# Kernel tuning notes

Measured on AMD Instinct MI355X. Metric: run time of the kernel, lower is better.

The kernel has to match this reference:

```python
"""Hybrid decoder layer (Hymba-style parallel head groups) with adaLN conditioning.

One layer:
  mod = SiLU(c) @ W_ada + b_ada -> (shift1, scale1, gate1, shift2, scale2, gate2)
  h   = RMSNorm(x) * (1 + scale1) + shift1
  u   = h @ W_in  (single combined projection; columns split among head groups)
    conv group (1024 ch):  y_conv = B * causal_depthwise_conv3(C * H)
    NSA group (8 heads x 128, 2 kv heads): compressed / selected / sliding-window
        branches, each with its own K/V columns, combined by sigmoid gates
  x   = x + gate1 * ([RMSNorm(y_conv) | RMSNorm(y_nsa)] @ W_out)
  h   = RMSNorm(x) * (1 + scale2) + shift2
  x   = x + gate2 * (relu(h @ W1)^2 @ W2)
Output: RMSNorm(x).
Inputs: x (BATCH, SEQ, D_MODEL), c (BATCH, D_MODEL), per-layer weights stacked on a
leading DEPTH axis. Output: (BATCH, SEQ, D_MODEL).
"""
import jax, jax.numpy as jnp
from jax import lax
import numpy as np

D_MODEL = 2048
BATCH = 4
SEQ = 8192
DEPTH = 1

D_MIX = D_MODEL
D_CONV = D_MIX // 2
CONV_WIDTH = 3
N_HEADS = 8
HEAD_DIM = 128
D_ATTN = N_HEADS * HEAD_DIM
N_KV_HEADS = 2
GQA_GROUP = N_HEADS // N_KV_HEADS
D_KV = N_KV_HEADS * HEAD_DIM
N_BRANCH = 3
CMP_LEN = 32
CMP_STRIDE = 16
CMP_HIDDEN = 256
SLC_LEN = 64
N_SLC = 16
WINDOW = 512
Q_BLOCK = 128
ROPE_THETA = 10000.0
D_FF = 4 * D_MODEL
EPS = 1e-6
FORCE_BONUS = 1e4
D_IN = 3 * D_CONV + D_ATTN + 2 * N_BRANCH * D_KV + N_BRANCH * N_HEADS


def rms_norm(x, g):
    xf = x.astype(jnp.float32)
    y = xf * lax.rsqrt(jnp.mean(xf * xf, axis=-1, keepdims=True) + EPS)
    return (y * g.astype(jnp.float32)).astype(x.dtype)


def modulate(h, shift, scale):
    return h * (1 + scale[:, None, :]) + shift[:, None, :]


def rope_tables(seq):
    inv = ROPE_THETA ** (-jnp.arange(0, HEAD_DIM, 2, dtype=jnp.float32) / HEAD_DIM)
    ang = jnp.arange(seq, dtype=jnp.float32)[:, None] * inv[None, :]
    return jnp.cos(ang), jnp.sin(ang)


def apply_rope(x, cos, sin):
    xf = x.astype(jnp.float32)
    x1, x2 = jnp.split(xf, 2, axis=-1)
    c = cos[:, None, :]
    s = sin[:, None, :]
    return jnp.concatenate([x1 * c - x2 * s, x2 * c + x1 * s], axis=-1).astype(x.dtype)


def masked_softmax(s, mask):
    s = jnp.where(mask, s, jnp.finfo(jnp.float32).min)
    p = jax.nn.softmax(s, axis=-1)
    return jnp.where(mask, p, 0.0)


def split_points():
    sizes = [D_CONV, D_CONV, D_CONV, D_ATTN] + [D_KV] * (2 * N_BRANCH) + [N_BRANCH * N_HEADS]
    return [int(v) for v in np.cumsum(sizes)[:-1]]


def short_conv_mixer(u_b, u_c, u_h, conv_w, conv_b):
    v = u_c * u_h
    S = v.shape[1]
    vp = jnp.pad(v, ((0, 0), (CONV_WIDTH - 1, 0), (0, 0)))
    z = conv_b + sum(conv_w[k] * vp[:, k:k + S] for k in range(CONV_WIDTH))
    return u_b * z


def compress(kv, pe, w1, w2):
    S = kv.shape[2]
    n_cmp = (S - CMP_LEN) // CMP_STRIDE + 1
    idx = jnp.arange(n_cmp)[:, None] * CMP_STRIDE + jnp.arange(CMP_LEN)[None, :]
    blocks = kv[:, :, idx, :] + pe
    flat = blocks.reshape(blocks.shape[:3] + (CMP_LEN * HEAD_DIM,))
    return jax.nn.gelu(flat @ w1) @ w2


def nsa_attention(q, k_cmp, v_cmp, k_slc, v_slc, k_win, v_win, gates):
    B, _, S, _ = q.shape
    n_cmp = k_cmp.shape[2]
    n_slc = S // SLC_LEN
    top = min(N_SLC, n_slc)
    n_qb = S // Q_BLOCK
    scale = HEAD_DIM ** -0.5
    cmp_end = jnp.arange(n_cmp) * CMP_STRIDE + CMP_LEN - 1
    ci = jnp.arange(n_cmp)[:, None]
    sj = jnp.arange(n_slc)[None, :]
    cmp_to_slc = ((ci * CMP_STRIDE <= sj * SLC_LEN + SLC_LEN - 1)
                  & (ci * CMP_STRIDE + CMP_LEN - 1 >= sj * SLC_LEN)).astype(jnp.float32)
    k_blocks = k_slc.reshape(B, N_KV_HEADS, n_slc, SLC_LEN, HEAD_DIM)
    v_blocks = v_slc.reshape(B, N_KV_HEADS, n_slc, SLC_LEN, HEAD_DIM)
    pad = ((0, 0), (0, 0), (WINDOW, 0), (0, 0))
    k_wp = jnp.pad(k_win, pad)
    v_wp = jnp.pad(v_win, pad)
    bi = jnp.arange(B)[:, None, None, None]
    gi = jnp.arange(N_KV_HEADS)[None, :, None, None]
    blk_ids = jnp.arange(n_slc)[None, :]
    in_blk = jnp.arange(SLC_LEN)

    def one_block(qb):
        qs = qb * Q_BLOCK
        t = qs + jnp.arange(Q_BLOCK)
        qbk = lax.dynamic_slice_in_dim(q, qs, Q_BLOCK, axis=2).reshape(
            B, N_KV_HEADS, GQA_GROUP, Q_BLOCK, HEAD_DIM)
        s = jnp.einsum('bgrqd,bgnd->bgrqn', qbk, k_cmp).astype(jnp.float32) * scale
        p_cmp = masked_softmax(s, cmp_end[None, :] <= t[:, None])
        o_cmp = jnp.einsum('bgrqn,bgnd->bgrqd', p_cmp.astype(v_cmp.dtype), v_cmp)
        imp = jnp.einsum('bgrqn,nj->bgqj', p_cmp, cmp_to_slc)
        cur = (t // SLC_LEN)[:, None]
        valid = blk_ids * SLC_LEN <= t[:, None]
        forced = (blk_ids == 0) | (blk_ids == cur) | (blk_ids == cur - 1)
        score = jnp.where(valid, imp + jnp.where(forced, FORCE_BONUS, 0.0), -1.0)
        _, sel = lax.top_k(score, top)
        k_sel = k_blocks[bi, gi, sel].reshape(B, N_KV_HEADS, Q_BLOCK, top * SLC_LEN, HEAD_DIM)
        v_sel = v_blocks[bi, gi, sel].reshape(B, N_KV_HEADS, Q_BLOCK, top * SLC_LEN, HEAD_DIM)
        pos = (sel[..., None] * SLC_LEN + in_blk).reshape(B, N_KV_HEADS, Q_BLOCK, top * SLC_LEN)
        s = jnp.einsum('bgrqd,bgqkd->bgrqk', qbk, k_sel).astype(jnp.float32) * scale
        p = masked_softmax(s, (pos <= t[:, None])[:, :, None])
        o_slc = jnp.einsum('bgrqk,bgqkd->bgrqd', p.astype(v_sel.dtype), v_sel)
        kw = lax.dynamic_slice_in_dim(k_wp, qs, WINDOW + Q_BLOCK, axis=2)
        vw = lax.dynamic_slice_in_dim(v_wp, qs, WINDOW + Q_BLOCK, axis=2)
        kpos = (qs - WINDOW + jnp.arange(WINDOW + Q_BLOCK))[None, :]
        wmask = (kpos >= 0) & (kpos <= t[:, None]) & (kpos > t[:, None] - WINDOW)
        s = jnp.einsum('bgrqd,bgkd->bgrqk', qbk, kw).astype(jnp.float32) * scale
        p = masked_softmax(s, wmask)
        o_win = jnp.einsum('bgrqk,bgkd->bgrqd', p.astype(vw.dtype), vw)
        g = lax.dynamic_slice_in_dim(gates, qs, Q_BLOCK, axis=1).reshape(
            B, Q_BLOCK, N_KV_HEADS, GQA_GROUP, N_BRANCH).transpose(0, 2, 3, 1, 4)
        return g[..., 0:1] * o_cmp + g[..., 1:2] * o_slc + g[..., 2:3] * o_win

    out = lax.map(one_block, jnp.arange(n_qb))
    return out.transpose(1, 0, 4, 2, 3, 5).reshape(B, S, D_ATTN)


def setup_inputs(seed: int = 0) -> dict:
    key = jax.random.key(seed)
    ks = jax.random.split(key, 24)
    f32 = jnp.float32

    def nrm(k, shape, s):
        return jax.random.normal(k, shape, f32) * s

    L = DEPTH
    return {
        "x": nrm(ks[0], (BATCH, SEQ, D_MODEL), 1.0),
        "c": nrm(ks[1], (BATCH, D_MODEL), 1.0),
        "w_ada": nrm(ks[2], (L, D_MODEL, 6 * D_MODEL), 0.5 * D_MODEL ** -0.5),
        "b_ada": nrm(ks[3], (L, 6 * D_MODEL), 0.02),
        "norm1_g": 1.0 + nrm(ks[4], (L, D_MODEL), 0.02),
        "w_in": nrm(ks[5], (L, D_MODEL, D_IN), D_MODEL ** -0.5),
        "conv_w": nrm(ks[6], (L, CONV_WIDTH, D_CONV), CONV_WIDTH ** -0.5),
        "conv_b": nrm(ks[7], (L, D_CONV), 0.02),
        "cmp_pe_k": nrm(ks[8], (L, CMP_LEN, HEAD_DIM), 0.1),
        "cmp_pe_v": nrm(ks[9], (L, CMP_LEN, HEAD_DIM), 0.1),
        "cmp_w1_k": nrm(ks[10], (L, CMP_LEN * HEAD_DIM, CMP_HIDDEN), (CMP_LEN * HEAD_DIM) ** -0.5),
        "cmp_w2_k": nrm(ks[11], (L, CMP_HIDDEN, HEAD_DIM), CMP_HIDDEN ** -0.5),
        "cmp_w1_v": nrm(ks[12], (L, CMP_LEN * HEAD_DIM, CMP_HIDDEN), (CMP_LEN * HEAD_DIM) ** -0.5),
        "cmp_w2_v": nrm(ks[13], (L, CMP_HIDDEN, HEAD_DIM), CMP_HIDDEN ** -0.5),
        "gnorm_conv_g": 1.0 + nrm(ks[14], (L, D_CONV), 0.02),
        "gnorm_attn_g": 1.0 + nrm(ks[15], (L, D_ATTN), 0.02),
        "w_out": nrm(ks[16], (L, D_MIX, D_MODEL), D_MIX ** -0.5),
        "norm2_g": 1.0 + nrm(ks[17], (L, D_MODEL), 0.02),
        "w_ff1": nrm(ks[18], (L, D_MODEL, D_FF), D_MODEL ** -0.5),
        "w_ff2": nrm(ks[19], (L, D_FF, D_MODEL), D_FF ** -0.5),
        "normf_g": 1.0 + nrm(ks[20], (D_MODEL,), 0.02),
    }


def reference(x, c, w_ada, b_ada, norm1_g, w_in, conv_w, conv_b, cmp_pe_k, cmp_pe_v,
              cmp_w1_k, cmp_w2_k, cmp_w1_v, cmp_w2_v, gnorm_conv_g, gnorm_attn_g,
              w_out, norm2_g, w_ff1, w_ff2, normf_g):
    B, S, _ = x.shape
    cos, sin = rope_tables(S)
    mod_all = jnp.einsum('bd,ldm->lbm', jax.nn.silu(c), w_ada) + b_ada[:, None, :]
    cuts = split_points()

    def kv_heads(t, rope):
        t = t.reshape(B, S, N_KV_HEADS, HEAD_DIM)
        if rope:
            t = apply_rope(t, cos, sin)
        return t.transpose(0, 2, 1, 3)

    for l in range(DEPTH):
        sh1, sc1, g1, sh2, sc2, g2 = jnp.split(mod_all[l], 6, axis=-1)
        h = modulate(rms_norm(x, norm1_g[l]), sh1, sc1)
        u = h @ w_in[l]
        u_b, u_c, u_h, q, kc, vc, ksl, vsl, kwn, vwn, gl = jnp.split(u, cuts, axis=-1)
        y_conv = short_conv_mixer(u_b, u_c, u_h, conv_w[l], conv_b[l])
        q = apply_rope(q.reshape(B, S, N_HEADS, HEAD_DIM), cos, sin).transpose(0, 2, 1, 3)
        k_cmp = compress(kv_heads(kc, True), cmp_pe_k[l], cmp_w1_k[l], cmp_w2_k[l])
        v_cmp = compress(kv_heads(vc, False), cmp_pe_v[l], cmp_w1_v[l], cmp_w2_v[l])
        gates = jax.nn.sigmoid(gl.astype(jnp.float32)).astype(x.dtype).reshape(
            B, S, N_HEADS, N_BRANCH)
        y_attn = nsa_attention(q, k_cmp, v_cmp, kv_heads(ksl, True), kv_heads(vsl, False),
                               kv_heads(kwn, True), kv_heads(vwn, False), gates)
        mixed = jnp.concatenate([rms_norm(y_conv, gnorm_conv_g[l]),
                                 rms_norm(y_attn, gnorm_attn_g[l])], axis=-1)
        x = x + g1[:, None, :] * (mixed @ w_out[l])
        h = modulate(rms_norm(x, norm2_g[l]), sh2, sc2)
        x = x + g2[:, None, :] * (jnp.square(jax.nn.relu(h @ w_ff1[l])) @ w_ff2[l])
    return rms_norm(x, normf_g)
```

## Files before the change

kernel.hip:

```cpp
#include <hip/hip_runtime.h>
#include <hip/hip_cooperative_groups.h>
#include <cstdint>
#include <cstdio>
namespace cg = cooperative_groups;


#define LAS __attribute__((address_space(3)))
typedef _Float16 h16;
typedef _Float16 half8 __attribute__((ext_vector_type(8)));
typedef _Float16 half4 __attribute__((ext_vector_type(4)));
typedef _Float16 half2v __attribute__((ext_vector_type(2)));
typedef float f32x4 __attribute__((ext_vector_type(4)));
typedef float f32x2 __attribute__((ext_vector_type(2)));
typedef unsigned u32x4 __attribute__((ext_vector_type(4)));
typedef unsigned u32x2 __attribute__((ext_vector_type(2)));

constexpr int NB = 4, SEQ = 8192, NT = NB * SEQ, DM = 2048, DIN = 5656, DINP = 5888, DFF = 8192;
constexpr int OFF_UB = 0, OFF_UC = 1024, OFF_UH = 2048, OFF_Q = 3072, OFF_KC = 4096, OFF_VC = 4352, OFF_KS = 4608, OFF_VS = 4864,
              OFF_KW = 5120, OFF_VW = 5376, OFF_GL = 5632;
constexpr float EPS = 1e-6f;
constexpr int NTHR = 512;
constexpr int LDS_BYTES = 136 * 1024;

constexpr size_t WS_BAR   = 0;
constexpr size_t WS_BAR_BYTES = 16384;
constexpr size_t WS_MOD   = 16384;
constexpr size_t WS_B1P   = WS_MOD + (size_t)4 * 12288 * 4;
constexpr size_t WS_WIN   = WS_B1P + (size_t)2 * 32 * 256 * 4;
constexpr size_t WS_WOUT  = WS_WIN + (size_t)DINP * DM * 2;
constexpr size_t WS_W1    = WS_WOUT + (size_t)DM * DM * 2;
constexpr size_t WS_W2    = WS_W1 + (size_t)DFF * DM * 2;
constexpr size_t WS_CW1K  = WS_W2 + (size_t)DFF * DM * 2;
constexpr size_t WS_CW1V  = WS_CW1K + (size_t)256 * 4096 * 2;
constexpr size_t WS_CW2K  = WS_CW1V + (size_t)256 * 4096 * 2;
constexpr size_t WS_CW2V  = WS_CW2K + (size_t)128 * 256 * 2;
constexpr size_t WS_KCMP  = WS_CW2V + (size_t)128 * 256 * 2;
constexpr size_t WS_VCMP  = WS_KCMP + (size_t)8 * 512 * 128 * 2;
constexpr size_t WS_H     = WS_VCMP + (size_t)8 * 512 * 128 * 2;
constexpr size_t WS_BIG   = WS_H + (size_t)NT * DM * 2;
constexpr size_t WS_U     = WS_BIG;
constexpr size_t WS_YACC  = WS_U + (size_t)NT * DINP * 2;
constexpr size_t WS_HID   = WS_BIG;
constexpr size_t WS_END   = WS_BIG + (size_t)NT * DFF * 2;
static_assert(WS_YACC + (size_t)NT * 1024 * 4 <= WS_END, "ws map");
static_assert(WS_END <= (size_t)1073741824, "ws map fits 4x largest tensor");
static_assert(WS_WIN % 256 == 0 && WS_H % 256 == 0 && WS_BIG % 256 == 0 && WS_YACC % 256 == 0, "alignment");

namespace pg8 {
constexpr int BM = 256, BK = 64, HALF = 128, HTB = HALF * BK * 2, STAGE_BYTES = 8 * HTB, NXCD = 8, WGM = 8;
__host__ __device__ __forceinline__ int lds_byte(int r, int c) { const int st = (r >> 4) * 2 + (c >> 5), rr = r & 15, cc = c & 31, ob = rr * 64 + cc * 2; return st * 1024 + (ob ^ (((ob >> 9) & 1) << 5)); }
__host__ __device__ __forceinline__ void stage_rc(int b, int& R, int& C) { const int st = b / 1024, sb = b % 1024, swz = sb ^ (((sb >> 9) & 1) << 5); R = (st >> 1) * 16 + swz / 64; C = (st & 1) * 32 + (swz % 64) / 2; }
__host__ __device__ __forceinline__ int perm32(int rho) { const int n = rho >> 4, i = rho & 15; return 8 * (i >> 2) + 4 * n + (i & 3); }

struct Unit { int pm, pn; };
struct Gemm { const h16* A; const h16* Bt; int M, N, K; };

struct StaticOrder {
    int nM, nN, nwg, G, c;
    __host__ __device__ void init(int M, int N, int G_, int c_) { nM = M / BM; nN = N / BM; nwg = nM * nN; G = G_; c = c_; }
    __host__ __device__ bool next(int i, Unit& u) const {
        const long L = (long)i * G + c; if (L >= nwg) return false;
        int wgid = (int)L; { const int q = nwg / NXCD, r = nwg % NXCD, xcd = wgid % NXCD, off = wgid / NXCD; wgid = (xcd < r ? xcd * (q + 1) : r * (q + 1) + (xcd - r) * q) + off; }
        const int nig = WGM * nN, gid = wgid / nig, fm = gid * WGM, gsz = (nM - fm) < WGM ? (nM - fm) : WGM;
        u.pm = fm + ((wgid % nig) % gsz); u.pn = (wgid % nig) / gsz; return true;
    }
    __device__ __forceinline__ void a_ready(const Unit&) const {}
    __device__ __forceinline__ void done(const Unit&) const {}
};

__device__ __forceinline__ unsigned pk_h2(float lo, float hi) { half2v v; v.x = (h16)lo; v.y = (h16)hi; return __builtin_bit_cast(unsigned, v); }
__device__ __forceinline__ unsigned pk_bf2(float lo, float hi) { unsigned r; asm("v_cvt_pk_bf16_f32 %0, %1, %2" : "=v"(r) : "v"(lo), "v"(hi)); return r; }
template <bool BF> __device__ __forceinline__ unsigned pk2(float lo, float hi) { return BF ? pk_bf2(lo, hi) : pk_h2(lo, hi); }
typedef short bfx8 __attribute__((ext_vector_type(8)));

template <int ACT, bool BF = false> struct EpiF16 {
    static constexpr bool PERM = true, AFTER_DRAIN = false;
    h16* O; int ldc;
    __device__ __forceinline__ void operator()(const f32x4 (&acc)[2][2][4][2], const Unit& u, int wr, int wc, int fr, int fq) const {
        const int row0 = u.pm * BM + wr * 64 + fr; const int col0 = u.pn * BM + wc * 32 + 8 * fq;
#pragma unroll
        for (int ai = 0; ai < 2; ++ai)
#pragma unroll
            for (int m = 0; m < 4; ++m) { h16* rowp = O + (size_t)(row0 + ai * HALF + m * 16) * ldc + col0;
#pragma unroll
                for (int bj = 0; bj < 2; ++bj) { f32x4 v0 = acc[ai][bj][m][0], v1 = acc[ai][bj][m][1];
                    if (ACT == 1) {
#pragma unroll
                        for (int j = 0; j < 4; ++j) { const float a = fmaxf(v0[j], 0.f), b = fmaxf(v1[j], 0.f); v0[j] = a * a; v1[j] = b * b; } }
                    u32x4 w; w.x = pk2<BF>(v0[0], v0[1]); w.y = pk2<BF>(v0[2], v0[3]); w.z = pk2<BF>(v1[0], v1[1]); w.w = pk2<BF>(v1[2], v1[3]);
                    *(u32x4*)(rowp + bj * HALF) = w; } }
    }
};
struct EpiRes {
    static constexpr bool PERM = false, AFTER_DRAIN = false;
    const float* base; float* out; const float* gate; int gate_ld;
    __device__ __forceinline__ void operator()(const f32x4 (&acc)[2][2][4][2], const Unit& u, int wr, int wc, int fr, int fq) const {
        const int row0 = u.pm * BM + wr * 64 + fr, col0 = u.pn * BM + wc * 32 + 4 * fq; const int b = (u.pm * BM) / SEQ;
        f32x4 gv[2][2];
#pragma unroll
        for (int bj = 0; bj < 2; ++bj)
#pragma unroll
            for (int n = 0; n < 2; ++n) gv[bj][n] = *(const f32x4*)(gate + (size_t)b * gate_ld + col0 + bj * HALF + n * 16);
#pragma unroll
        for (int ai = 0; ai < 2; ++ai)
#pragma unroll
            for (int m = 0; m < 4; ++m) { const size_t ro = (size_t)(row0 + ai * HALF + m * 16) * DM + col0;
#pragma unroll
                for (int bj = 0; bj < 2; ++bj)
#pragma unroll
                    for (int n = 0; n < 2; ++n) { const f32x4 bv = *(const f32x4*)(base + ro + bj * HALF + n * 16);
                        *(f32x4*)(out + ro + bj * HALF + n * 16) = bv + gv[bj][n] * acc[ai][bj][m][n]; } }
    }
};

template <bool BF16, class Epi, class Sched, bool ALIGN_EPI = true, bool SP2 = true>
__device__ __forceinline__ void gemm_phase(LAS unsigned char* lds, const Gemm g, const Sched& S, const Epi& E) {
    const int tid = threadIdx.x, wid = __builtin_amdgcn_readfirstlane(tid >> 6), lane = tid & 63, wr = wid >> 2, wc = wid & 3, fr = lane & 15, fq = lane >> 4;
    const int K = g.K, nt = K / BK;
    unsigned voffA[2], voffB[2];
#pragma unroll
    for (int i = 0; i < 2; ++i) { int R, C; stage_rc(tid * 16 + i * 8192, R, C); const int Rb = Epi::PERM ? ((R & ~31) + perm32(R & 31)) : R;
        voffA[i] = (unsigned)(R * K + C) * 2u; voffB[i] = (unsigned)(Rb * K + C) * 2u; }
    const size_t kstep = (size_t)(BK * 2);
    const size_t hstep = (size_t)HALF * K * 2;
    const size_t tstep = 2 * hstep;
    const unsigned ldsw = (unsigned)wid * 1024u;
    const int aoff = lds_byte(wr * 64 + fr, fq * 8), boff = lds_byte(wc * 32 + fr, fq * 8);
#define PG8_SA(b, h) (((b) * 2 + (h)) * HTB)
#define PG8_SB(b, h) ((4 + (b) * 2 + (h)) * HTB)
#define PG8_STAGE(bufoff, gbase, voff) do { _Pragma("unroll") for (int _i = 0; _i < 2; ++_i) \
        __builtin_amdgcn_global_load_lds((const unsigned*)((const char*)(gbase) + (voff)[_i]), (LAS unsigned*)(lds + (bufoff) + ldsw + _i * 8192), 16, 0, 0); } while (0)
#define PG8_LDA(dst, b, h) do { _Pragma("unroll") for (int m = 0; m < 4; ++m) _Pragma("unroll") for (int k = 0; k < 2; ++k) dst[m][k] = *(const LAS half8*)(lds + PG8_SA(b, h) + aoff + m * 2048 + k * 1024); } while (0)
#define PG8_LDB(dst, b, h) do { _Pragma("unroll") for (int n = 0; n < 2; ++n) _Pragma("unroll") for (int k = 0; k < 2; ++k) dst[n][k] = *(const LAS half8*)(lds + PG8_SB(b, h) + boff + n * 2048 + k * 1024); } while (0)
#define PG8_MMA(ai, bj, At, Bt) do { __builtin_amdgcn_s_setprio(1); _Pragma("unroll") for (int m = 0; m < 4; ++m) _Pragma("unroll") for (int n = 0; n < 2; ++n) _Pragma("unroll") for (int k = 0; k < 2; ++k) \
        acc[ai][bj][m][n] = BF16 ? __builtin_amdgcn_mfma_f32_16x16x32_bf16(__builtin_bit_cast(bfx8, Bt[n][k]), __builtin_bit_cast(bfx8, At[m][k]), acc[ai][bj][m][n], 0, 0, 0) \
                                 : __builtin_amdgcn_mfma_f32_16x16x32_f16(Bt[n][k], At[m][k], acc[ai][bj][m][n], 0, 0, 0); __builtin_amdgcn_s_setprio(0); } while (0)
#define PG8_WAIT_V(n) asm volatile("s_waitcnt vmcnt(" #n ")" ::: "memory")
#define PG8_WAIT_L(n) asm volatile("s_waitcnt lgkmcnt(" #n ")" ::: "memory")
#define PG8_BAR __builtin_amdgcn_s_barrier()
#define PG8_SCHED __builtin_amdgcn_sched_barrier(0)
    Unit cur, nxt; int ui = 0;
    if (!S.next(0, cur)) return;
    f32x4 acc[2][2][4][2];
#pragma unroll
// ... 115 lines not shown
#pragma unroll
      for (int i = 0; i < 8; ++i) { const int k = kt * 64 + r + 8 * i, n = ntl * 256 + 4 * c4;
          v[i] = (f32x4){0.f, 0.f, 0.f, 0.f}; if (n < N) v[i] = *(const f32x4*)(W + (size_t)k * N + n); }
#pragma unroll
      for (int i = 0; i < 8; ++i) *(LAS f32x4*)(scr + (r + 8 * i) * 260 + 4 * c4) = v[i]; }
    __syncthreads();
    { const int n = tid >> 1, hf = tid & 1;
      if (ntl * 256 + n < Nout) {
#pragma unroll
          for (int q = 0; q < 4; ++q) { float f[8];
#pragma unroll
              for (int j = 0; j < 8; ++j) f[j] = scr[(32 * hf + 8 * q + j) * 260 + n];
              u32x4 o;
              if (bf) { o.x = pg8::pk_bf2(f[0], f[1]); o.y = pg8::pk_bf2(f[2], f[3]); o.z = pg8::pk_bf2(f[4], f[5]); o.w = pg8::pk_bf2(f[6], f[7]); }
              else    { o.x = pg8::pk_h2(f[0], f[1]);  o.y = pg8::pk_h2(f[2], f[3]);  o.z = pg8::pk_h2(f[4], f[5]);  o.w = pg8::pk_h2(f[6], f[7]); }
              *(u32x4*)(Wt + (size_t)(ntl * 256 + n) * K + kt * 64 + 32 * hf + 8 * q) = o; } } }
    __syncthreads();
}

__device__ __forceinline__ void p0_prologue(const Ptrs& P, LAS unsigned char* lds, int G, int bid) {
    const int tid = threadIdx.x;
    LAS float* scr = (LAS float*)lds;
    unsigned char* ws = P.ws;
    for (int it = bid; it < P0_ITEMS; it += G) {
        if (it < P0_ADA) {
            LAS float* sc = scr;
            LAS float* red = scr + 8192;
            const float* c = P.in[1];
            for (int i = tid; i < 8192; i += NTHR) { const float v = c[i]; sc[i] = v / (1.f + __expf(-v)); }
            __syncthreads();
            const int cl = tid & 15, kg = tid >> 4;
            f32x4 a0 = {0, 0, 0, 0}, a1 = a0, a2 = a0, a3 = a0;
            const float* W = P.in[2] + 64 * it + 4 * cl;
#pragma unroll 4
            for (int k = kg; k < 2048; k += 32) { const f32x4 w = *(const f32x4*)(W + (size_t)k * 12288);
                a0 += sc[k] * w; a1 += sc[2048 + k] * w; a2 += sc[4096 + k] * w; a3 += sc[6144 + k] * w; }
#pragma unroll
            for (int j = 0; j < 4; ++j) { red[(kg * 4 + 0) * 64 + 4 * cl + j] = a0[j]; red[(kg * 4 + 1) * 64 + 4 * cl + j] = a1[j];
                red[(kg * 4 + 2) * 64 + 4 * cl + j] = a2[j]; red[(kg * 4 + 3) * 64 + 4 * cl + j] = a3[j]; }
            __syncthreads();
            if (tid < 256) { const int b = tid >> 6, col = tid & 63; float s = 0.f;
                for (int q = 0; q < 32; ++q) s += red[(q * 4 + b) * 64 + col];
                ((float*)(ws + WS_MOD))[b * 12288 + 64 * it + col] = s + P.in[3][64 * it + col]; }
            __syncthreads();
        } else if (it < P0_OFF_TWIN) {
            const int q = it - P0_OFF_B1, kv = q >> 5, part = q & 31;
            const float* pe = P.in[8 + kv]; const float* W1 = P.in[kv ? 12 : 10];
            const int col = tid & 255, kh = tid >> 8; float s = 0.f;
            for (int k = 128 * part + 64 * kh; k < 128 * part + 64 * kh + 64; ++k) s += pe[k] * W1[(size_t)k * 256 + col];
            scr[tid] = s; __syncthreads();
            if (tid < 256) ((float*)(ws + WS_B1P))[(kv * 32 + part) * 256 + tid] = scr[tid] + scr[tid + 256];
            __syncthreads();
        } else if (it < P0_OFF_TWOUT) transpose_tile(P.in[5], DM, DIN, DINP, (h16*)(ws + WS_WIN), it - P0_OFF_TWIN, scr, tid);
        else if (it < P0_OFF_TW1)     transpose_tile(P.in[16], DM, DM, DM, (h16*)(ws + WS_WOUT), it - P0_OFF_TWOUT, scr, tid, true);
        else if (it < P0_OFF_TW2)     transpose_tile(P.in[18], DM, DFF, DFF, (h16*)(ws + WS_W1), it - P0_OFF_TW1, scr, tid, true);
        else if (it < P0_OFF_TC1K)    transpose_tile(P.in[19], DFF, DM, DM, (h16*)(ws + WS_W2), it - P0_OFF_TW2, scr, tid, true);
        else if (it < P0_OFF_TC1V)    transpose_tile(P.in[10], 4096, 256, 256, (h16*)(ws + WS_CW1K), it - P0_OFF_TC1K, scr, tid);
        else if (it < P0_OFF_TC2K)    transpose_tile(P.in[12], 4096, 256, 256, (h16*)(ws + WS_CW1V), it - P0_OFF_TC1V, scr, tid);
        else if (it < P0_OFF_TC2V)    transpose_tile(P.in[11], 256, 128, 128, (h16*)(ws + WS_CW2K), it - P0_OFF_TC2K, scr, tid);
        else                          transpose_tile(P.in[13], 256, 128, 128, (h16*)(ws + WS_CW2V), it - P0_OFF_TC2V, scr, tid);
    }
}

template <bool BF> __device__ __forceinline__ void norm_mod_rows(const float* __restrict__ X, const float* __restrict__ gw, const float* __restrict__ mod, int sh_off, int sc_off,
                                              h16* __restrict__ H, int G, int bid) {
    const int lane = threadIdx.x & 63, wave = threadIdx.x >> 6;
    for (int r = bid * 8 + wave; r < NT; r += G * 8) {
        const int b = r >> 13; const float* xr = X + (size_t)r * DM; f32x4 v[8]; float ss = 0.f;
#pragma unroll
        for (int i = 0; i < 8; ++i) { v[i] = *(const f32x4*)(xr + 4 * (lane + 64 * i)); ss += v[i][0] * v[i][0] + v[i][1] * v[i][1] + v[i][2] * v[i][2] + v[i][3] * v[i][3]; }
        ss = wave_sum(ss); const float rstd = rsqrtf(ss * (1.f / DM) + EPS);
        const float* mb = mod + (size_t)b * 12288;
#pragma unroll
        for (int i = 0; i < 8; ++i) { const int c = 4 * (lane + 64 * i);
            const f32x4 g = *(const f32x4*)(gw + c), sh = *(const f32x4*)(mb + sh_off + c), sc = *(const f32x4*)(mb + sc_off + c);
            const f32x4 o = (v[i] * rstd) * g * (1.f + sc) + sh;
            u32x2 w; w.x = pg8::pk2<BF>(o[0], o[1]); w.y = pg8::pk2<BF>(o[2], o[3]);
            *(u32x2*)(H + (size_t)r * DM + c) = w; }
    }
}
__device__ __forceinline__ void final_norm_rows(float* __restrict__ X, const float* __restrict__ gw, int G, int bid) {
    const int lane = threadIdx.x & 63, wave = threadIdx.x >> 6;
    for (int r = bid * 8 + wave; r < NT; r += G * 8) {
        float* xr = X + (size_t)r * DM; f32x4 v[8]; float ss = 0.f;
#pragma unroll
        for (int i = 0; i < 8; ++i) { v[i] = *(const f32x4*)(xr + 4 * (lane + 64 * i)); ss += v[i][0] * v[i][0] + v[i][1] * v[i][1] + v[i][2] * v[i][2] + v[i][3] * v[i][3]; }
        ss = wave_sum(ss); const float rstd = rsqrtf(ss * (1.f / DM) + EPS);
#pragma unroll
        for (int i = 0; i < 8; ++i) { const int c = 4 * (lane + 64 * i); const f32x4 g = *(const f32x4*)(gw + c); *(f32x4*)(xr + c) = (v[i] * rstd) * g; }
    }
}

__device__ __forceinline__ void post_u_rows(const Ptrs& P, int G, int bid) {
    const int lane = threadIdx.x & 63, wave = threadIdx.x >> 6;
    h16* U = (h16*)(P.ws + WS_U); h16* MIX = (h16*)(P.ws + WS_H);
    const float* cw = P.in[6]; const float* cb = P.in[7]; const float* gcv = P.in[14];
    const int hsel = lane >> 3, c8 = lane & 7;
    float inv[8];
#pragma unroll
    for (int e = 0; e < 8; ++e) inv[e] = (float)exp2(-(double)(8 * c8 + e) * (13.287712379549449 / 64.0));
    float wcb[16], wc0[16], wc1[16], wc2[16], wg[16];
#pragma unroll
    for (int hf = 0; hf < 2; ++hf)
#pragma unroll
        for (int j = 0; j < 8; ++j) { const int ch = 512 * hf + 8 * lane + j; wcb[8 * hf + j] = cb[ch]; wc0[8 * hf + j] = cw[ch]; wc1[8 * hf + j] = cw[1024 + ch]; wc2[8 * hf + j] = cw[2048 + ch]; wg[8 * hf + j] = gcv[ch]; }
    for (int r = bid * 8 + wave; r < NT; r += G * 8) {
        const int pos = r & (SEQ - 1); h16* u = U + (size_t)r * DINP;
        float cs[8], sn[8];
#pragma unroll
        for (int e = 0; e < 8; ++e) { const float ang = (float)pos * inv[e];
            double rev = (double)ang * 0.15915494309189535; rev -= __builtin_rint(rev);
            const float rf = (float)rev; cs[e] = __builtin_amdgcn_cosf(rf); sn[e] = __builtin_amdgcn_sinf(rf); }
#pragma unroll
        for (int rd = 0; rd < 2; ++rd) {
            const int base = rd == 0 ? OFF_Q + 128 * hsel : (hsel < 2 ? OFF_KC + 128 * hsel : (hsel < 4 ? OFF_KS + 128 * (hsel - 2) : OFF_KW + 128 * (hsel - 4)));
            if (rd == 0 || hsel < 6) {
                const half8 x1 = *(const half8*)(u + base + 8 * c8), x2 = *(const half8*)(u + base + 64 + 8 * c8); half8 o1, o2;
#pragma unroll
                for (int e = 0; e < 8; ++e) { const float a = (float)x1[e], bq = (float)x2[e]; o1[e] = (h16)(a * cs[e] - bq * sn[e]); o2[e] = (h16)(bq * cs[e] + a * sn[e]); }
                *(half8*)(u + base + 8 * c8) = o1; *(half8*)(u + base + 64 + 8 * c8) = o2; }
        }
        float y[16]; float ss = 0.f;
// ... 277 lines not shown
            AF_ISSUE(0, KC, VC, 128, 0, true);
            if (ntc > 1) AF_ISSUE(1, KC, VC, 128, 64, true);
#pragma unroll 1
            for (int T = 0; T < ntc; ++T) {
                if (T + 1 < ntc) AF_WAITV(4); else AF_WAITV(0);
                AF_BAR();
                if (T + 2 < ntc) AF_ISSUE((T + 2) % 3, KC, VC, 128, 64 * (T + 2), true);
                af_qk<true, true>(lds + (T % 3) * 32768, kl, qf, s);
                half8 pf[2][2];
#pragma unroll
                for (int ct = 0; ct < 2; ++ct) {
                    if (1024 * T + 1039 > 64 * qb) af_maskraw(s[ct], 1024 * T + 31, 16, fq, tq[ct], NEGBIG);
#pragma unroll
                    for (int kt = 0; kt < 4; ++kt) {
#pragma unroll
                        for (int jj = 0; jj < 4; ++jj) s[ct][kt][jj] = __builtin_amdgcn_exp2f(__builtin_fmaf(s[ct][kt][jj], SC, -m[ct])) * il[ct];
                        float s4 = (s[ct][kt][0] + s[ct][kt][1]) + (s[ct][kt][2] + s[ct][kt][3]), s3 = s[ct][kt][3];
                        s4 += __shfl_xor(s4, 1); s4 += __shfl_xor(s4, 2); s3 += __shfl_xor(s3, 1); s3 += __shfl_xor(s3, 2);
                        if (hh == 0) { LAS float* ip = IMP + (4 * ct + qi) * 132 + 16 * T + 4 * kt + fq;
                            __hip_atomic_fetch_add(ip, s4, __ATOMIC_RELAXED, __HIP_MEMORY_SCOPE_WORKGROUP);
                            __hip_atomic_fetch_add(ip + 1, s3, __ATOMIC_RELAXED, __HIP_MEMORY_SCOPE_WORKGROUP); }
                    }
                    af_pack(s[ct], pf[ct]); }
                af_pv<true, true>(lds + (T % 3) * 32768 + 16384, vl0, vz, pf, o);
            }
#pragma unroll
            for (int ct = 0; ct < 2; ++ct) { int _ln; asm volatile("v_mov_b32 %0, %1" : "=v"(_ln) : "v"(lane));
                const int fr_ = _ln & 15, fq_ = _ln >> 4, hh_ = fr_ & 3;
                const size_t row = (size_t)b * SEQ + 64 * qb + 8 * w + 4 * ct + (fr_ >> 2);
                const float g0 = af_sigmoid((float)U[row * DINP + OFF_GL + (4 * g + hh_) * 3 + 0]);
                af_write(Y, row, (4 * g + hh_) * 128 + 4 * fq_, o[ct], g0, false); }
            __syncthreads();
#pragma unroll 1
            for (int ql = 0; ql < 8; ++ql) {
                LAS float* rowp = IMP + ql * 132;
                float sc0, sc1;
                { const int j = lane; const bool valid = j <= qb, forced = (j == 0) || (j == qb) || (j == qb - 1); const float v = rowp[j]; sc0 = valid ? v + (forced ? 1.0e4f : 0.f) : -1.f; rowp[j] = sc0; }
                { const int j = lane + 64; const bool valid = j <= qb, forced = (j == 0) || (j == qb) || (j == qb - 1); const float v = rowp[j]; sc1 = valid ? v + (forced ? 1.0e4f : 0.f) : -1.f; rowp[j] = sc1; }
                int r0 = 0, r1 = 0;
                for (int j4 = 0; j4 <= qb; j4 += 4) { const f32x4 v4 = *(const LAS f32x4*)(rowp + j4);
#pragma unroll
                    for (int e = 0; e < 4; ++e) { const int j = j4 + e; const float v = v4[e];
                        r0 += (v > sc0 || (v == sc0 && j < lane)) ? 1 : 0; r1 += (v > sc1 || (v == sc1 && j < lane + 64)) ? 1 : 0; } }
                const unsigned long long blo = __ballot(r0 < 16 && lane <= qb), bhi = __ballot(r1 < 16 && lane + 64 <= qb);
                if (lane == 0) { LAS unsigned* sp = SELM + (8 * w + ql) * 4; sp[0] = (unsigned)blo; sp[1] = (unsigned)(blo >> 32); sp[2] = (unsigned)bhi; sp[3] = (unsigned)(bhi >> 32); }
            }
            __syncthreads();
#pragma unroll 1
            for (int br = 1; br < 3; ++br) {
                const h16* KB = Ub + (br == 1 ? OFF_KS : OFF_KW) + g * 128;
                const h16* VB = Ub + (br == 1 ? OFF_VS : OFF_VW) + g * 128;
                const int j_lo = br == 1 ? 0 : (qb >= 8 ? qb - 8 : 0);
                const int nt = qb - j_lo + 1;
                m[0] = m[1] = -1.0e30f; l[0] = l[1] = 0.f;
#pragma unroll
                for (int ct = 0; ct < 2; ++ct)
#pragma unroll
                    for (int dt = 0; dt < 8; ++dt) o[ct][dt] = (f32x4){0.f, 0.f, 0.f, 0.f};
                AF_ISSUE(0, KB, VB, DINP, 64 * j_lo, true);
                if (nt > 1) AF_ISSUE(1, KB, VB, DINP, 64 * (j_lo + 1), true);
                if (nt > 2) AF_ISSUE(2, KB, VB, DINP, 64 * (j_lo + 2), true);
#pragma unroll 1
                for (int i = 0; i < nt; ++i) {
                    const int j = j_lo + i;
                    if (i + 2 < nt) AF_WAITV(8); else if (i + 1 < nt) AF_WAITV(4); else AF_WAITV(0);
                    AF_BAR();
                    if (i + 3 < nt) AF_ISSUE((i + 3) & 3, KB, VB, DINP, 64 * (j + 3), true);
                    int hi[2], lo[2]; bool act[2];
                    const bool needmask = (j == qb) || (br == 2 && 64 * j <= 64 * qb + 63 - 512);
#pragma unroll
                    for (int ct = 0; ct < 2; ++ct) {
                        if (br == 1) { const unsigned wd = SELM[(8 * w + 4 * ct + qi) * 4 + (j >> 5)]; const bool bit = (wd >> (j & 31)) & 1u;
                            act[ct] = __ballot(bit) != 0ull; hi[ct] = bit ? tq[ct] : -1; lo[ct] = NEGBIG; }
                        else { act[ct] = true; hi[ct] = tq[ct]; lo[ct] = tq[ct] - 512; }
                    }
                    const LAS unsigned char* stg = lds + (i & 3) * 32768;
                    if (act[0] && act[1]) af_tile_online<true, true>(stg, kl, vl0, vz, qf, s, m, l, o, needmask, 64 * j, fq, hi, lo, SC);
                    else if (act[0])      af_tile_online<true, false>(stg, kl, vl0, vz, qf, s, m, l, o, needmask, 64 * j, fq, hi, lo, SC);
                    else if (act[1])      af_tile_online<false, true>(stg, kl, vl0, vz, qf, s, m, l, o, needmask, 64 * j, fq, hi, lo, SC);
                }
#pragma unroll
                for (int ct = 0; ct < 2; ++ct) { int _ln; asm volatile("v_mov_b32 %0, %1" : "=v"(_ln) : "v"(lane));
                    const int fr_ = _ln & 15, fq_ = _ln >> 4, hh_ = fr_ & 3;
                    const size_t row = (size_t)b * SEQ + 64 * qb + 8 * w + 4 * ct + (fr_ >> 2);
                    float lt = l[ct]; lt += __shfl_xor(lt, 16); lt += __shfl_xor(lt, 32);
                    const float gg = af_sigmoid((float)U[row * DINP + OFF_GL + (4 * g + hh_) * 3 + br]);
                    (void)af_write(Y, row, (4 * g + hh_) * 128 + 4 * fq_, o[ct], lt > 0.f ? gg / lt : 0.f, true); }
                AF_BAR();
            }
        }
        {
            h16* MIX = (h16*)(P.ws + WS_H); const float* gw = P.in[15];
            int _ln; asm volatile("v_mov_b32 %0, %1" : "=v"(_ln) : "v"(lane));
            const int fr_ = _ln & 15, fq_ = _ln >> 4, hh_ = fr_ & 3;
#pragma unroll 1
            for (int ct = 0; ct < 2; ++ct) {
                const size_t row = (size_t)b * SEQ + 64 * qb + 8 * w + 4 * ct + (fr_ >> 2);
                float sv = 0.f;
#pragma unroll 1
                for (int g2 = 0; g2 < 2; ++g2)
#pragma unroll
                    for (int dt = 0; dt < 8; ++dt) { const f32x4 v = *(const f32x4*)(Y + row * 1024 + (4 * g2 + hh_) * 128 + 16 * dt + 4 * fq_);
                        sv += (v[0] * v[0] + v[1] * v[1]) + (v[2] * v[2] + v[3] * v[3]); }
                sv += __shfl_xor(sv, 1); sv += __shfl_xor(sv, 2); sv += __shfl_xor(sv, 16); sv += __shfl_xor(sv, 32);
                const float rstd = rsqrtf(sv * (1.f / 1024.f) + EPS);
#pragma unroll 1
                for (int g2 = 0; g2 < 2; ++g2)
#pragma unroll
                    for (int dt = 0; dt < 8; ++dt) { const int ch = (4 * g2 + hh_) * 128 + 16 * dt + 4 * fq_;
                        const f32x4 v = *(const f32x4*)(Y + row * 1024 + ch); const f32x4 gv = *(const f32x4*)(gw + ch); const f32x4 ov = v * rstd * gv;
                        u32x2 wv; wv.x = pg8::pk_bf2(ov[0], ov[1]); wv.y = pg8::pk_bf2(ov[2], ov[3]);
                        *(u32x2*)(MIX + row * DM + 1024 + ch) = wv; }
            }
        }
    }
}

#define XB_TMO      128
#define XB_XCNT(j)  (256  + 64 * (j))
#define XB_XSUB(j)  (1280 + 64 * (j))
#define XB_XGEN(j)  (2304 + 64 * (j))
#define XB_TOP      3328
#define XB_TOPGEN   3392
#define XCD_BAR_WORDS 3456
#define XB_SPIN_CAP (1u << 18)
__device__ __forceinline__ unsigned xb_ld(unsigned* p)              { return __hip_atomic_load(p, __ATOMIC_RELAXED, __HIP_MEMORY_SCOPE_AGENT); }
__device__ __forceinline__ unsigned xb_add(unsigned* p, unsigned v) { return __hip_atomic_fetch_add(p, v, __ATOMIC_RELAXED, __HIP_MEMORY_SCOPE_AGENT); }
__device__ __forceinline__ unsigned xb_xcc_id() { return (unsigned)__builtin_amdgcn_s_getreg((3 << 11) | 20) & 0xFu; }
#define XB_SPIN(cond, bar) do { unsigned _sp = 0; while (cond) { __builtin_amdgcn_s_sleep(1); \
    if ((++_sp & 255u) == 0u) { if (xb_ld(&(bar)[XB_TMO])) break; if (_sp > XB_SPIN_CAP) { atomicAdd(&(bar)[XB_TMO], 1u); break; } } } } while (0)
struct XcdBarrier { unsigned* bar; unsigned x; volatile LAS unsigned* st; };
__device__ __forceinline__ XcdBarrier xcd_barrier_post(unsigned* bar, volatile LAS unsigned* st) {
// ... 32 lines not shown
            if (og + 1u == (tg + 1u) * nx) xb_add(&bar[XB_TOPGEN], 1u);
            else XB_SPIN(xb_ld(&bar[XB_TOPGEN]) == tg, bar);
            __builtin_amdgcn_fence(__ATOMIC_ACQUIRE, "agent");
            xb_add(&bar[XB_XGEN(b.x)], 1u);
            asm volatile("s_waitcnt vmcnt(0)" ::: "memory");
        } else {
            XB_SPIN(xb_ld(&bar[XB_XGEN(b.x)]) == gen, bar);
            __builtin_amdgcn_fence(__ATOMIC_ACQUIRE, "agent");
            asm volatile("s_waitcnt vmcnt(0)" ::: "memory");
        }
    }
    __syncthreads();
}

constexpr int NPHASE = 12;
struct Args { Ptrs p; int ph_lo, ph_hi; };

__global__ void __launch_bounds__(NTHR, 2) mega(Args args) {
    extern __shared__ __attribute__((aligned(16))) unsigned char lds_raw[];
    LAS unsigned char* lds = (LAS unsigned char*)lds_raw;
    const Ptrs& P = args.p;
    const int G = gridDim.x, bid = blockIdx.x;
    unsigned char* ws = P.ws;
    const float* mod = (const float*)(ws + WS_MOD);
    const int lo = args.ph_lo, hi = args.ph_hi;
    volatile LAS unsigned* MISC = (volatile LAS unsigned*)(lds + LDS_BYTES - 64);
    if (threadIdx.x < 16) MISC[threadIdx.x] = 0u;
    __syncthreads();
    XcdBarrier xbar; xbar.bar = (unsigned*)(ws + WS_BAR); xbar.x = 0; xbar.st = MISC;
    if (hi - lo > 1) xbar = xcd_barrier_post((unsigned*)(ws + WS_BAR), MISC);
#define PHASE_BEGIN(n) if (lo <= (n) && (n) < hi) {
#define PHASE_END(n) if ((n) + 1 < hi) { if (G != 256) cg::this_grid().sync(); else xcd_barrier(xbar); } }
    PHASE_BEGIN(0) p0_prologue(P, lds, G, bid); PHASE_END(0)
    PHASE_BEGIN(1) norm_mod_rows<false>(P.in[0], P.in[4], mod, 0, 2048, (h16*)(ws + WS_H), G, bid); PHASE_END(1)
    PHASE_BEGIN(2) { pg8::Gemm g{(const h16*)(ws + WS_H), (const h16*)(ws + WS_WIN), NT, DINP, DM}; pg8::StaticOrder S; S.init(NT, DINP, G, bid);
                  pg8::EpiF16<0> E{(h16*)(ws + WS_U), DINP}; pg8::gemm_phase<false>(lds, g, S, E); } PHASE_END(2)
    PHASE_BEGIN(3) post_u_rows(P, G, bid); PHASE_END(3)
    PHASE_BEGIN(4) compress_phase(P, lds, G, bid); PHASE_END(4)
    PHASE_BEGIN(5) attn_fast(P, lds, G, bid); PHASE_END(5)
    PHASE_BEGIN(7) { pg8::Gemm g{(const h16*)(ws + WS_H), (const h16*)(ws + WS_WOUT), NT, DM, DM}; pg8::StaticOrder S; S.init(NT, DM, G, bid);
                  pg8::EpiRes E{P.in[0], P.out, mod + 2 * 2048, 12288}; pg8::gemm_phase<true>(lds, g, S, E); } PHASE_END(7)
    PHASE_BEGIN(8) norm_mod_rows<true>(P.out, P.in[17], mod, 3 * 2048, 4 * 2048, (h16*)(ws + WS_H), G, bid); PHASE_END(8)
    PHASE_BEGIN(9) { pg8::Gemm g{(const h16*)(ws + WS_H), (const h16*)(ws + WS_W1), NT, DFF, DM}; pg8::StaticOrder S; S.init(NT, DFF, G, bid);
                  pg8::EpiF16<1, true> E{(h16*)(ws + WS_HID), DFF}; pg8::gemm_phase<true>(lds, g, S, E); } PHASE_END(9)
    PHASE_BEGIN(10) { pg8::Gemm g{(const h16*)(ws + WS_HID), (const h16*)(ws + WS_W2), NT, DM, DFF}; pg8::StaticOrder S; S.init(NT, DM, G, bid);
                   pg8::EpiRes E{P.out, P.out, mod + 5 * 2048, 12288}; pg8::gemm_phase<true>(lds, g, S, E); } PHASE_END(10)
    PHASE_BEGIN(11) final_norm_rows(P.out, P.in[20], G, bid); PHASE_END(11)
}

extern "C" void kernel_launch(void* const* d_in, const int* in_sizes, int n_in, void* d_out, int out_size, void* d_ws, size_t ws_size, hipStream_t stream) {
    static int grid = 0;
    if (grid == 0) {
        if (n_in != 21 || out_size != NT * DM || ws_size < WS_END) { fprintf(stderr, "kernel_launch: unexpected shapes (n_in %d out %d ws %zu need %zu)\n", n_in, out_size, ws_size, (size_t)WS_END); grid = -1; return; }
        int dev = 0, cus = 0, per_cu = 0;
        hipGetDevice(&dev); hipDeviceGetAttribute(&cus, hipDeviceAttributeMultiprocessorCount, dev);
        if (hipFuncSetAttribute((const void*)mega, hipFuncAttributeMaxDynamicSharedMemorySize, LDS_BYTES) != hipSuccess) { fprintf(stderr, "kernel_launch: hipFuncSetAttribute failed\n"); grid = -1; return; }
        if (hipOccupancyMaxActiveBlocksPerMultiprocessor(&per_cu, (const void*)mega, NTHR, LDS_BYTES) != hipSuccess || per_cu < 1) { fprintf(stderr, "kernel_launch: occupancy query says %d\n", per_cu); per_cu = 1; }
        (void)hipGetLastError();
        grid = cus * 1;
        fprintf(stderr, "kernel_launch: cus %d per_cu %d grid %d\n", cus, per_cu, grid);
    }
    if (grid < 0) return;
    if (hipMemsetAsync((char*)d_ws + WS_BAR, 0, WS_BAR_BYTES, stream) != hipSuccess) { fprintf(stderr, "kernel_launch: memset failed\n"); return; }
    Args a{};
    for (int i = 0; i < 21; ++i) a.p.in[i] = (const float*)d_in[i];
    a.p.out = (float*)d_out; a.p.ws = (unsigned char*)d_ws;
    a.ph_lo = 0; a.ph_hi = NPHASE;
    void* kargs[] = {&a};
    hipError_t e = hipLaunchCooperativeKernel((const void*)mega, dim3(grid), dim3(NTHR), kargs, LDS_BYTES, stream);
    if (e != hipSuccess) fprintf(stderr, "cooperative launch failed: %s (grid %d)\n", hipGetErrorString(e), grid);
}
```

Measured before the change: 4.280 ms.

## Keep residual stream in fp16 workspace between output and FFN phases

The residual after the mixer output projection and FFN is now stored as fp16 in a new workspace buffer, not fp32 in the output tensor. The residual epilogues switch to the permuted column layout and write packed halves, and the second norm, FFN residual and final norm read fp16. This halves residual-stream memory traffic across several phases, at the cost of fp16 rounding on the residual. It also processes two query rows per iteration in the top-k selection loop and changes unroll factors in the prologue and attention gather.

```diff
diff --git a/kernel.hip b/kernel.hip
--- a/kernel.hip
+++ b/kernel.hip
@@ -43,7 +43,9 @@
 constexpr size_t WS_HID   = WS_BIG;
 constexpr size_t WS_END   = WS_BIG + (size_t)NT * DFF * 2;
 static_assert(WS_YACC + (size_t)NT * 1024 * 4 <= WS_END, "ws map");
-static_assert(WS_END <= (size_t)1073741824, "ws map fits 4x largest tensor");
+constexpr size_t WS_X1H   = WS_END;
+constexpr size_t WS_END2  = WS_X1H + (size_t)NT * DM * 2;
+static_assert(WS_END2 <= (size_t)1073741824, "ws map fits 4x largest tensor");
 static_assert(WS_WIN % 256 == 0 && WS_H % 256 == 0 && WS_BIG % 256 == 0 && WS_YACC % 256 == 0, "alignment");
 
 namespace pg8 {
@@ -91,25 +93,28 @@
                     *(u32x4*)(rowp + bj * HALF) = w; } }
     }
 };
-struct EpiRes {
-    static constexpr bool PERM = false, AFTER_DRAIN = false;
-    const float* base; float* out; const float* gate; int gate_ld;
+template <bool BASE_F32> struct EpiRes {
+    static constexpr bool PERM = true, AFTER_DRAIN = false;
+    const void* base; h16* out; const float* gate; int gate_ld;
     __device__ __forceinline__ void operator()(const f32x4 (&acc)[2][2][4][2], const Unit& u, int wr, int wc, int fr, int fq) const {
-        const int row0 = u.pm * BM + wr * 64 + fr, col0 = u.pn * BM + wc * 32 + 4 * fq; const int b = (u.pm * BM) / SEQ;
+        const int row0 = u.pm * BM + wr * 64 + fr, col0 = u.pn * BM + wc * 32 + 8 * fq; const int b = (u.pm * BM) / SEQ;
         f32x4 gv[2][2];
 #pragma unroll
         for (int bj = 0; bj < 2; ++bj)
 #pragma unroll
-            for (int n = 0; n < 2; ++n) gv[bj][n] = *(const f32x4*)(gate + (size_t)b * gate_ld + col0 + bj * HALF + n * 16);
+            for (int n = 0; n < 2; ++n) gv[bj][n] = *(const f32x4*)(gate + (size_t)b * gate_ld + col0 + bj * HALF + 4 * n);
 #pragma unroll
         for (int ai = 0; ai < 2; ++ai)
 #pragma unroll
             for (int m = 0; m < 4; ++m) { const size_t ro = (size_t)(row0 + ai * HALF + m * 16) * DM + col0;
 #pragma unroll
-                for (int bj = 0; bj < 2; ++bj)
-#pragma unroll
-                    for (int n = 0; n < 2; ++n) { const f32x4 bv = *(const f32x4*)(base + ro + bj * HALF + n * 16);
-                        *(f32x4*)(out + ro + bj * HALF + n * 16) = bv + gv[bj][n] * acc[ai][bj][m][n]; } }
+                for (int bj = 0; bj < 2; ++bj) { f32x4 b0, b1;
+                    if (BASE_F32) { b0 = *(const f32x4*)((const float*)base + ro + bj * HALF); b1 = *(const f32x4*)((const float*)base + ro + bj * HALF + 4); }
+                    else { const half8 hb = *(const half8*)((const h16*)base + ro + bj * HALF);
+                           b0 = (f32x4){(float)hb[0], (float)hb[1], (float)hb[2], (float)hb[3]}; b1 = (f32x4){(float)hb[4], (float)hb[5], (float)hb[6], (float)hb[7]}; }
+                    const f32x4 v0 = b0 + gv[bj][0] * acc[ai][bj][m][0], v1 = b1 + gv[bj][1] * acc[ai][bj][m][1];
+                    u32x4 w; w.x = pk_h2(v0[0], v0[1]); w.y = pk_h2(v0[2], v0[3]); w.z = pk_h2(v1[0], v1[1]); w.w = pk_h2(v1[2], v1[3]);
+                    *(u32x4*)(out + ro + bj * HALF) = w; } }
     }
 };
 
@@ -291,7 +296,7 @@
             const int cl = tid & 15, kg = tid >> 4;
             f32x4 a0 = {0, 0, 0, 0}, a1 = a0, a2 = a0, a3 = a0;
             const float* W = P.in[2] + 64 * it + 4 * cl;
-#pragma unroll 4
+#pragma unroll 8
             for (int k = kg; k < 2048; k += 32) { const f32x4 w = *(const f32x4*)(W + (size_t)k * 12288);
                 a0 += sc[k] * w; a1 += sc[2048 + k] * w; a2 += sc[4096 + k] * w; a3 += sc[6144 + k] * w; }
 #pragma unroll
@@ -321,13 +326,19 @@
     }
 }
 
-template <bool BF> __device__ __forceinline__ void norm_mod_rows(const float* __restrict__ X, const float* __restrict__ gw, const float* __restrict__ mod, int sh_off, int sc_off,
+template <bool BF, bool IN_F16> __device__ __forceinline__ void norm_mod_rows(const void* __restrict__ Xv, const float* __restrict__ gw, const float* __restrict__ mod, int sh_off, int sc_off,
                                               h16* __restrict__ H, int G, int bid) {
     const int lane = threadIdx.x & 63, wave = threadIdx.x >> 6;
     for (int r = bid * 8 + wave; r < NT; r += G * 8) {
-        const int b = r >> 13; const float* xr = X + (size_t)r * DM; f32x4 v[8]; float ss = 0.f;
-#pragma unroll
-        for (int i = 0; i < 8; ++i) { v[i] = *(const f32x4*)(xr + 4 * (lane + 64 * i)); ss += v[i][0] * v[i][0] + v[i][1] * v[i][1] + v[i][2] * v[i][2] + v[i][3] * v[i][3]; }
+        const int b = r >> 13; f32x4 v[8]; float ss = 0.f;
+        if (IN_F16) { const h16* xr = (const h16*)Xv + (size_t)r * DM;
+#pragma unroll
+            for (int i = 0; i < 8; ++i) { const half4 hv = *(const half4*)(xr + 4 * (lane + 64 * i)); v[i] = (f32x4){(float)hv[0], (float)hv[1], (float)hv[2], (float)hv[3]}; } }
+        else { const float* xr = (const float*)Xv + (size_t)r * DM;
+#pragma unroll
+            for (int i = 0; i < 8; ++i) v[i] = *(const f32x4*)(xr + 4 * (lane + 64 * i)); }
+#pragma unroll
+        for (int i = 0; i < 8; ++i) ss += v[i][0] * v[i][0] + v[i][1] * v[i][1] + v[i][2] * v[i][2] + v[i][3] * v[i][3];
         ss = wave_sum(ss); const float rstd = rsqrtf(ss * (1.f / DM) + EPS);
         const float* mb = mod + (size_t)b * 12288;
 #pragma unroll
@@ -338,15 +349,16 @@
             *(u32x2*)(H + (size_t)r * DM + c) = w; }
     }
 }
-__device__ __forceinline__ void final_norm_rows(float* __restrict__ X, const float* __restrict__ gw, int G, int bid) {
+__device__ __forceinline__ void final_norm_rows(const h16* __restrict__ X, float* __restrict__ O, const float* __restrict__ gw, int G, int bid) {
     const int lane = threadIdx.x & 63, wave = threadIdx.x >> 6;
     for (int r = bid * 8 + wave; r < NT; r += G * 8) {
-        float* xr = X + (size_t)r * DM; f32x4 v[8]; float ss = 0.f;
-#pragma unroll
-        for (int i = 0; i < 8; ++i) { v[i] = *(const f32x4*)(xr + 4 * (lane + 64 * i)); ss += v[i][0] * v[i][0] + v[i][1] * v[i][1] + v[i][2] * v[i][2] + v[i][3] * v[i][3]; }
+        const h16* xr = X + (size_t)r * DM; f32x4 v[8]; float ss = 0.f;
+#pragma unroll
+        for (int i = 0; i < 8; ++i) { const half4 hv = *(const half4*)(xr + 4 * (lane + 64 * i)); v[i] = (f32x4){(float)hv[0], (float)hv[1], (float)hv[2], (float)hv[3]};
+            ss += v[i][0] * v[i][0] + v[i][1] * v[i][1] + v[i][2] * v[i][2] + v[i][3] * v[i][3]; }
         ss = wave_sum(ss); const float rstd = rsqrtf(ss * (1.f / DM) + EPS);
 #pragma unroll
-        for (int i = 0; i < 8; ++i) { const int c = 4 * (lane + 64 * i); const f32x4 g = *(const f32x4*)(gw + c); *(f32x4*)(xr + c) = (v[i] * rstd) * g; }
+        for (int i = 0; i < 8; ++i) { const int c = 4 * (lane + 64 * i); const f32x4 g = *(const f32x4*)(gw + c); *(f32x4*)(O + (size_t)r * DM + c) = (v[i] * rstd) * g; }
     }
 }
 
@@ -690,18 +702,23 @@
                 af_write(Y, row, (4 * g + hh_) * 128 + 4 * fq_, o[ct], g0, false); }
             __syncthreads();
 #pragma unroll 1
-            for (int ql = 0; ql < 8; ++ql) {
-                LAS float* rowp = IMP + ql * 132;
-                float sc0, sc1;
-                { const int j = lane; const bool valid = j <= qb, forced = (j == 0) || (j == qb) || (j == qb - 1); const float v = rowp[j]; sc0 = valid ? v + (forced ? 1.0e4f : 0.f) : -1.f; rowp[j] = sc0; }
-                { const int j = lane + 64; const bool valid = j <= qb, forced = (j == 0) || (j == qb) || (j == qb - 1); const float v = rowp[j]; sc1 = valid ? v + (forced ? 1.0e4f : 0.f) : -1.f; rowp[j] = sc1; }
-                int r0 = 0, r1 = 0;
-                for (int j4 = 0; j4 <= qb; j4 += 4) { const f32x4 v4 = *(const LAS f32x4*)(rowp + j4);
-#pragma unroll
-                    for (int e = 0; e < 4; ++e) { const int j = j4 + e; const float v = v4[e];
-                        r0 += (v > sc0 || (v == sc0 && j < lane)) ? 1 : 0; r1 += (v > sc1 || (v == sc1 && j < lane + 64)) ? 1 : 0; } }
-                const unsigned long long blo = __ballot(r0 < 16 && lane <= qb), bhi = __ballot(r1 < 16 && lane + 64 <= qb);
-                if (lane == 0) { LAS unsigned* sp = SELM + (8 * w + ql) * 4; sp[0] = (unsigned)blo; sp[1] = (unsigned)(blo >> 32); sp[2] = (unsigned)bhi; sp[3] = (unsigned)(bhi >> 32); }
+            for (int ql = 0; ql < 8; ql += 2) {
+                LAS float* rowa = IMP + ql * 132; LAS float* rowb = rowa + 132;
+                float a0, a1, b0, b1;
+                { const int j = lane; const bool valid = j <= qb, forced = (j == 0) || (j == qb) || (j == qb - 1); const float bonus = forced ? 1.0e4f : 0.f;
+                  const float va = rowa[j], vb = rowb[j]; a0 = valid ? va + bonus : -1.f; b0 = valid ? vb + bonus : -1.f; rowa[j] = a0; rowb[j] = b0; }
+                { const int j = lane + 64; const bool valid = j <= qb, forced = (j == 0) || (j == qb) || (j == qb - 1); const float bonus = forced ? 1.0e4f : 0.f;
+                  const float va = rowa[j], vb = rowb[j]; a1 = valid ? va + bonus : -1.f; b1 = valid ? vb + bonus : -1.f; rowa[j] = a1; rowb[j] = b1; }
+                int ra0 = 0, ra1 = 0, rb0 = 0, rb1 = 0;
+                for (int j4 = 0; j4 <= qb; j4 += 4) { const f32x4 xa = *(const LAS f32x4*)(rowa + j4); const f32x4 xb = *(const LAS f32x4*)(rowb + j4);
+#pragma unroll
+                    for (int e = 0; e < 4; ++e) { const int j = j4 + e;
+                        ra0 += (xa[e] > a0 || (xa[e] == a0 && j < lane)) ? 1 : 0; ra1 += (xa[e] > a1 || (xa[e] == a1 && j < lane + 64)) ? 1 : 0;
+                        rb0 += (xb[e] > b0 || (xb[e] == b0 && j < lane)) ? 1 : 0; rb1 += (xb[e] > b1 || (xb[e] == b1 && j < lane + 64)) ? 1 : 0; } }
+                const unsigned long long alo = __ballot(ra0 < 16 && lane <= qb), ahi = __ballot(ra1 < 16 && lane + 64 <= qb);
+                const unsigned long long blo = __ballot(rb0 < 16 && lane <= qb), bhi = __ballot(rb1 < 16 && lane + 64 <= qb);
+                if (lane == 0) { LAS unsigned* sp = SELM + (8 * w + ql) * 4; sp[0] = (unsigned)alo; sp[1] = (unsigned)(alo >> 32); sp[2] = (unsigned)ahi; sp[3] = (unsigned)(ahi >> 32);
+                                 sp[4] = (unsigned)blo; sp[5] = (unsigned)(blo >> 32); sp[6] = (unsigned)bhi; sp[7] = (unsigned)(bhi >> 32); }
             }
             __syncthreads();
 #pragma unroll 1
@@ -755,7 +772,7 @@
             for (int ct = 0; ct < 2; ++ct) {
                 const size_t row = (size_t)b * SEQ + 64 * qb + 8 * w + 4 * ct + (fr_ >> 2);
                 float sv = 0.f;
-#pragma unroll 1
+#pragma unroll
                 for (int g2 = 0; g2 < 2; ++g2)
 #pragma unroll
                     for (int dt = 0; dt < 8; ++dt) { const f32x4 v = *(const f32x4*)(Y + row * 1024 + (4 * g2 + hh_) * 128 + 16 * dt + 4 * fq_);
@@ -854,26 +871,26 @@
 #define PHASE_BEGIN(n) if (lo <= (n) && (n) < hi) {
 #define PHASE_END(n) if ((n) + 1 < hi) { if (G != 256) cg::this_grid().sync(); else xcd_barrier(xbar); } }
     PHASE_BEGIN(0) p0_prologue(P, lds, G, bid); PHASE_END(0)
-    PHASE_BEGIN(1) norm_mod_rows<false>(P.in[0], P.in[4], mod, 0, 2048, (h16*)(ws + WS_H), G, bid); PHASE_END(1)
+    PHASE_BEGIN(1) norm_mod_rows<false, false>(P.in[0], P.in[4], mod, 0, 2048, (h16*)(ws + WS_H), G, bid); PHASE_END(1)
     PHASE_BEGIN(2) { pg8::Gemm g{(const h16*)(ws + WS_H), (const h16*)(ws + WS_WIN), NT, DINP, DM}; pg8::StaticOrder S; S.init(NT, DINP, G, bid);
                   pg8::EpiF16<0> E{(h16*)(ws + WS_U), DINP}; pg8::gemm_phase<false>(lds, g, S, E); } PHASE_END(2)
     PHASE_BEGIN(3) post_u_rows(P, G, bid); PHASE_END(3)
     PHASE_BEGIN(4) compress_phase(P, lds, G, bid); PHASE_END(4)
     PHASE_BEGIN(5) attn_fast(P, lds, G, bid); PHASE_END(5)
     PHASE_BEGIN(7) { pg8::Gemm g{(const h16*)(ws + WS_H), (const h16*)(ws + WS_WOUT), NT, DM, DM}; pg8::StaticOrder S; S.init(NT, DM, G, bid);
-                  pg8::EpiRes E{P.in[0], P.out, mod + 2 * 2048, 12288}; pg8::gemm_phase<true>(lds, g, S, E); } PHASE_END(7)
-    PHASE_BEGIN(8) norm_mod_rows<true>(P.out, P.in[17], mod, 3 * 2048, 4 * 2048, (h16*)(ws + WS_H), G, bid); PHASE_END(8)
+                  pg8::EpiRes<true> E{P.in[0], (h16*)(ws + WS_X1H), mod + 2 * 2048, 12288}; pg8::gemm_phase<true>(lds, g, S, E); } PHASE_END(7)
+    PHASE_BEGIN(8) norm_mod_rows<true, true>(ws + WS_X1H, P.in[17], mod, 3 * 2048, 4 * 2048, (h16*)(ws + WS_H), G, bid); PHASE_END(8)
     PHASE_BEGIN(9) { pg8::Gemm g{(const h16*)(ws + WS_H), (const h16*)(ws + WS_W1), NT, DFF, DM}; pg8::StaticOrder S; S.init(NT, DFF, G, bid);
                   pg8::EpiF16<1, true> E{(h16*)(ws + WS_HID), DFF}; pg8::gemm_phase<true>(lds, g, S, E); } PHASE_END(9)
     PHASE_BEGIN(10) { pg8::Gemm g{(const h16*)(ws + WS_HID), (const h16*)(ws + WS_W2), NT, DM, DFF}; pg8::StaticOrder S; S.init(NT, DM, G, bid);
-                   pg8::EpiRes E{P.out, P.out, mod + 5 * 2048, 12288}; pg8::gemm_phase<true>(lds, g, S, E); } PHASE_END(10)
-    PHASE_BEGIN(11) final_norm_rows(P.out, P.in[20], G, bid); PHASE_END(11)
+                   pg8::EpiRes<false> E{ws + WS_X1H, (h16*)(ws + WS_X1H), mod + 5 * 2048, 12288}; pg8::gemm_phase<true>(lds, g, S, E); } PHASE_END(10)
+    PHASE_BEGIN(11) final_norm_rows((const h16*)(ws + WS_X1H), P.out, P.in[20], G, bid); PHASE_END(11)
 }
 
 extern "C" void kernel_launch(void* const* d_in, const int* in_sizes, int n_in, void* d_out, int out_size, void* d_ws, size_t ws_size, hipStream_t stream) {
     static int grid = 0;
     if (grid == 0) {
-        if (n_in != 21 || out_size != NT * DM || ws_size < WS_END) { fprintf(stderr, "kernel_launch: unexpected shapes (n_in %d out %d ws %zu need %zu)\n", n_in, out_size, ws_size, (size_t)WS_END); grid = -1; return; }
+        if (n_in != 21 || out_size != NT * DM || ws_size < WS_END2) { fprintf(stderr, "kernel_launch: unexpected shapes (n_in %d out %d ws %zu need %zu)\n", n_in, out_size, ws_size, (size_t)WS_END2); grid = -1; return; }
         int dev = 0, cus = 0, per_cu = 0;
         hipGetDevice(&dev); hipDeviceGetAttribute(&cus, hipDeviceAttributeMultiprocessorCount, dev);
         if (hipFuncSetAttribute((const void*)mega, hipFuncAttributeMaxDynamicSharedMemorySize, LDS_BYTES) != hipSuccess) { fprintf(stderr, "kernel_launch: hipFuncSetAttribute failed\n"); grid = -1; return; }
```

Result: no change. 4.196 ms (-1.9%).
